# Kernel tuning notes

Measured on AMD Instinct MI355X. Metric: run time of the kernel, lower is better.

Reference implementation:

```python
"""One inference step (1 layer) of a hybrid decoder: parallel short-gated-convolution and
sliding-window GQA-with-sinks mixers sharing one combined input projection, merged by
per-channel sigmoid gates and one output projection, followed by a SwiGLU FFN.

Inputs:
  x_prompt     (BATCH, SEQ, D_MODEL)           new sequences, positions 0..SEQ-1
  x_sample     (DEC_BATCH, DEC_SEQ, D_MODEL)   new tokens at positions PAST_LEN..PAST_LEN+DEC_SEQ-1
  cache_k_win  (DEPTH, DEC_BATCH, W_BUF, N_KV_HEADS, HEAD_DIM)  last W_BUF=min(WINDOW,PAST_LEN) keys (normed, rotated)
  cache_v_win  (DEPTH, DEC_BATCH, W_BUF, N_KV_HEADS, HEAD_DIM)  last W_BUF values
  state_conv   (DEPTH, DEC_BATCH, CONV_WIDTH-1, D_CONV)          last conv input rows u = C*h
  weights (leading DEPTH axis): norm_mix, w_in, q_norm, k_norm, sinks, conv_w, w_out,
                                norm_ffn, w_gate_up, w_down
Returns tuple:
  (y_prompt (BATCH, SEQ, D_MODEL),
   y_sample (DEC_BATCH, DEC_SEQ, D_MODEL),
   prompt_k_win (DEPTH, BATCH, WINDOW, N_KV_HEADS, HEAD_DIM),
   prompt_v_win (DEPTH, BATCH, WINDOW, N_KV_HEADS, HEAD_DIM),
   prompt_conv  (DEPTH, BATCH, CONV_WIDTH-1, D_CONV),
   sample_k_win (DEPTH, DEC_BATCH, W_BUF, N_KV_HEADS, HEAD_DIM),
   sample_v_win (DEPTH, DEC_BATCH, W_BUF, N_KV_HEADS, HEAD_DIM),
   sample_conv  (DEPTH, DEC_BATCH, CONV_WIDTH-1, D_CONV))
"""
import jax, jax.numpy as jnp
from jax import lax
import numpy as np

D_MODEL = 2048
BATCH = 1
SEQ = 8192
DEPTH = 1
DEC_BATCH = 128
DEC_SEQ = 4
PAST_LEN = 8192

N_HEADS = 32
HEAD_DIM = 64
N_KV_HEADS = 4
GROUP = N_HEADS // N_KV_HEADS
D_ATTN = N_HEADS * HEAD_DIM
D_KV = N_KV_HEADS * HEAD_DIM
WINDOW = 128
BLOCK = WINDOW
D_CONV = D_MODEL
CONV_WIDTH = 3
D_FF = -(-8 * D_MODEL // (3 * 256)) * 256
ROPE_THETA = 10000.0
EPS = 1e-6
NEG_INF = -1e30
SPLIT_SIZES = (D_ATTN, D_KV, D_KV, D_CONV, D_CONV, D_CONV, D_ATTN, D_CONV)
D_IN = sum(SPLIT_SIZES)


def _rms_norm(x, g):
    x32 = x.astype(jnp.float32)
    y = x32 * lax.rsqrt(jnp.mean(x32 * x32, axis=-1, keepdims=True) + EPS)
    return (y * g.astype(jnp.float32)).astype(x.dtype)


def _rope(x, pos):
    inv = ROPE_THETA ** (-jnp.arange(0, HEAD_DIM, 2, dtype=jnp.float32) / HEAD_DIM)
    ang = pos.astype(jnp.float32)[:, None] * inv[None, :]
    cos = jnp.cos(ang)[:, None, :]
    sin = jnp.sin(ang)[:, None, :]
    x32 = x.astype(jnp.float32)
    x1, x2 = x32[..., : HEAD_DIM // 2], x32[..., HEAD_DIM // 2:]
    return jnp.concatenate([x1 * cos - x2 * sin, x2 * cos + x1 * sin], axis=-1).astype(x.dtype)


def _project(x, norm_g, w_in, q_g, k_g, pos):
    xn = _rms_norm(x, norm_g)
    z = xn @ w_in
    idx = [int(i) for i in np.cumsum(SPLIT_SIZES)[:-1]]
    q, k, v, h, b, c, ga, gc = jnp.split(z, idx, axis=-1)
    lead = x.shape[:-1]
    q = q.reshape(*lead, N_HEADS, HEAD_DIM)
    k = k.reshape(*lead, N_KV_HEADS, HEAD_DIM)
    v = v.reshape(*lead, N_KV_HEADS, HEAD_DIM)
    q = _rope(_rms_norm(q, q_g), pos)
    k = _rope(_rms_norm(k, k_g), pos)
    u = c * h
    return q, k, v, u, b, ga, gc


def _sink_attention(q, k, v, q_pos, k_pos, sinks):
    s = jnp.einsum('...qkgd,...skd->...kgqs', q, k).astype(jnp.float32) * (HEAD_DIM ** -0.5)
    rel = q_pos[..., :, None] - k_pos[..., None, :]
    valid = (rel >= 0) & (rel < WINDOW) & (k_pos[..., None, :] >= 0)
    s = jnp.where(valid[..., None, None, :, :], s, NEG_INF)
    sink = sinks.astype(jnp.float32).reshape(N_KV_HEADS, GROUP)[:, :, None, None]
    m = jnp.maximum(jnp.max(s, axis=-1, keepdims=True), sink)
    p = jnp.exp(s - m)
    p = p / (jnp.sum(p, axis=-1, keepdims=True) + jnp.exp(sink - m))
    return jnp.einsum('...kgqs,...skd->...qkgd', p.astype(v.dtype), v)


def _causal_conv(u_ext, w):
    t = u_ext.shape[1] - (CONV_WIDTH - 1)
    out = w[0] * u_ext[:, 0:t]
    for j in range(1, CONV_WIDTH):
        out = out + w[j] * u_ext[:, j:j + t]
    return out


def _merge_out(attn, conv, b, ga, gc, w_out):
    mix = jax.nn.sigmoid(ga) * attn + jax.nn.sigmoid(gc) * (b * conv)
    return mix @ w_out


def _ffn(x, norm_g, w_gate_up, w_down):
    h = _rms_norm(x, norm_g) @ w_gate_up
    g, u = jnp.split(h, 2, axis=-1)
    return (jax.nn.silu(g) * u) @ w_down


def _prompt_layer(x, norm_mix, w_in, q_norm, k_norm, sinks, conv_w, w_out, norm_ffn, w_gate_up, w_down):
    bsz, t, _ = x.shape
    pos = jnp.arange(t, dtype=jnp.int32)
    q, k, v, u, b, ga, gc = _project(x, norm_mix, w_in, q_norm, k_norm, pos)
    nb = t // BLOCK
    qb = q.reshape(bsz, nb, BLOCK, N_KV_HEADS, GROUP, HEAD_DIM)

    def band(a):
        ab = a.reshape(bsz, nb, BLOCK, N_KV_HEADS, HEAD_DIM)
        prev = jnp.pad(ab[:, :-1], ((0, 0), (1, 0), (0, 0), (0, 0), (0, 0)))
        return jnp.concatenate([prev, ab], axis=2)

    q_pos = pos.reshape(nb, BLOCK)
    k_pos = jnp.concatenate([q_pos - BLOCK, q_pos], axis=1)
    attn = _sink_attention(qb, band(k), band(v), q_pos, k_pos, sinks).reshape(bsz, t, D_ATTN)
    u_ext = jnp.pad(u, ((0, 0), (CONV_WIDTH - 1, 0), (0, 0)))
    conv = _causal_conv(u_ext, conv_w)
    y = x + _merge_out(attn, conv, b, ga, gc, w_out)
    y = y + _ffn(y, norm_ffn, w_gate_up, w_down)
    w_buf = min(WINDOW, t)
    return y, k[:, t - w_buf:], v[:, t - w_buf:], u_ext[:, -(CONV_WIDTH - 1):]


def _sample_layer(x, k_buf, v_buf, conv_buf, norm_mix, w_in, q_norm, k_norm, sinks, conv_w, w_out, norm_ffn, w_gate_up, w_down):
    nseq, t, _ = x.shape
    w_buf = k_buf.shape[1]
    pos = PAST_LEN + jnp.arange(t, dtype=jnp.int32)
    q, k, v, u, b, ga, gc = _project(x, norm_mix, w_in, q_norm, k_norm, pos)
    k_all = jnp.concatenate([k_buf.astype(k.dtype), k], axis=1)
    v_all = jnp.concatenate([v_buf.astype(v.dtype), v], axis=1)
    k_pos = jnp.concatenate([PAST_LEN - w_buf + jnp.arange(w_buf, dtype=jnp.int32), pos])
    qg = q.reshape(nseq, t, N_KV_HEADS, GROUP, HEAD_DIM)
    attn = _sink_attention(qg, k_all, v_all, pos, k_pos, sinks).reshape(nseq, t, D_ATTN)
    u_ext = jnp.concatenate([conv_buf.astype(u.dtype), u], axis=1)
    conv = _causal_conv(u_ext, conv_w)
    y = x + _merge_out(attn, conv, b, ga, gc, w_out)
    y = y + _ffn(y, norm_ffn, w_gate_up, w_down)
    return y, k_all[:, -w_buf:], v_all[:, -w_buf:], u_ext[:, -(CONV_WIDTH - 1):]


def setup_inputs(seed: int = 0) -> dict:
    key = jax.random.key(seed)
    ks = jax.random.split(key, 16)
    f32 = jnp.float32
    w_buf = min(WINDOW, PAST_LEN)
    nrm = lambda k, shape: jax.random.normal(k, shape, dtype=f32)
    return {
        'x_prompt': nrm(ks[0], (BATCH, SEQ, D_MODEL)),
        'x_sample': nrm(ks[1], (DEC_BATCH, DEC_SEQ, D_MODEL)),
        'cache_k_win': nrm(ks[2], (DEPTH, DEC_BATCH, w_buf, N_KV_HEADS, HEAD_DIM)),
        'cache_v_win': nrm(ks[3], (DEPTH, DEC_BATCH, w_buf, N_KV_HEADS, HEAD_DIM)),
        'state_conv': nrm(ks[4], (DEPTH, DEC_BATCH, CONV_WIDTH - 1, D_CONV)),
        'norm_mix': 1.0 + 0.1 * nrm(ks[5], (DEPTH, D_MODEL)),
        'w_in': nrm(ks[6], (DEPTH, D_MODEL, D_IN)) * D_MODEL ** -0.5,
        'q_norm': 1.0 + 0.1 * nrm(ks[7], (DEPTH, HEAD_DIM)),
        'k_norm': 1.0 + 0.1 * nrm(ks[8], (DEPTH, HEAD_DIM)),
        'sinks': 0.5 * nrm(ks[9], (DEPTH, N_HEADS)),
        'conv_w': nrm(ks[10], (DEPTH, CONV_WIDTH, D_CONV)) * CONV_WIDTH ** -0.5,
        'w_out': nrm(ks[11], (DEPTH, D_ATTN, D_MODEL)) * D_ATTN ** -0.5,
        'norm_ffn': 1.0 + 0.1 * nrm(ks[12], (DEPTH, D_MODEL)),
        'w_gate_up': nrm(ks[13], (DEPTH, D_MODEL, 2 * D_FF)) * D_MODEL ** -0.5,
        'w_down': nrm(ks[14], (DEPTH, D_FF, D_MODEL)) * D_FF ** -0.5,
    }


def reference(x_prompt, x_sample, cache_k_win, cache_v_win, state_conv, norm_mix, w_in, q_norm, k_norm, sinks, conv_w, w_out, norm_ffn, w_gate_up, w_down):
    yp, ys = x_prompt, x_sample
    pk, pv, pc, sk, sv, sc = [], [], [], [], [], []
    for l in range(DEPTH):
        params = (norm_mix[l], w_in[l], q_norm[l], k_norm[l], sinks[l], conv_w[l],
                  w_out[l], norm_ffn[l], w_gate_up[l], w_down[l])
        yp, k_new, v_new, c_new = _prompt_layer(yp, *params)
        pk.append(k_new); pv.append(v_new); pc.append(c_new)
        ys, k_s, v_s, c_s = _sample_layer(ys, cache_k_win[l], cache_v_win[l], state_conv[l], *params)
        sk.append(k_s); sv.append(v_s); sc.append(c_s)
    return (yp, ys, jnp.stack(pk), jnp.stack(pv), jnp.stack(pc), jnp.stack(sk), jnp.stack(sv), jnp.stack(sc))
```

## Files before the change

kernel.hip:

```cpp
#include <hip/hip_runtime.h>
#include <hip/hip_cooperative_groups.h>
#include <cstdio>
namespace cg = cooperative_groups;
#define REP_P0 1
#define REP_P1 1
#define REP_P2 1
#define REP_P3 1
#define REP_P4 1
#define REP_SYNC 0

#define LAS __attribute__((address_space(3)))
#define DI __device__ __forceinline__
typedef unsigned short bf16_t;
typedef short bf16x8 __attribute__((ext_vector_type(8)));
typedef short s16x4 __attribute__((ext_vector_type(4)));
typedef float f32x4 __attribute__((ext_vector_type(4)));
typedef float f32x16 __attribute__((ext_vector_type(16)));
typedef unsigned u32x4 __attribute__((ext_vector_type(4)));
typedef unsigned u32x2 __attribute__((ext_vector_type(2)));

constexpr int DM = 2048, TP = 8192, TS = 512, MT = TP + TS, DIN = 12800, DFF = 5632, NGU = 2 * DFF;
constexpr float EPS = 1e-6f;
constexpr int NPOS = 8196;
constexpr size_t O_YP = 0, O_YS = (size_t)TP * DM, O_PK = O_YS + (size_t)TS * DM, O_PV = O_PK + 32768, O_PC = O_PV + 32768,
// ... 213 lines not shown

DI unsigned bperm(int src4, unsigned v) { return (unsigned)__builtin_amdgcn_ds_bpermute(src4, (int)v); }
DI u32x2 perm2(int src4, u32x2 v) { u32x2 r; r.x = bperm(src4, v.x); r.y = bperm(src4, v.y); return r; }
DI f32x4 perm4(int src4, f32x4 v) { f32x4 r; r[0] = __uint_as_float(bperm(src4, __float_as_uint(v[0]))); r[1] = __uint_as_float(bperm(src4, __float_as_uint(v[1])));
    r[2] = __uint_as_float(bperm(src4, __float_as_uint(v[2]))); r[3] = __uint_as_float(bperm(src4, __float_as_uint(v[3]))); return r; }

struct Epi1 {
    bf16_t *Q, *Kb, *Vb, *U, *BG, *SGA; const float *qg, *kg, *cosT, *sinT; float* out;
    DI void side_kv(float* pwin, float* swin, int row, int col, f32x4 v) const {
        if (row >= TP - 128 && row < TP) *(f32x4*)(pwin + (size_t)(row - (TP - 128)) * 256 + col) = v;
        if (row >= TP) { const int b = (row - TP) >> 2, i = (row - TP) & 3; *(f32x4*)(swin + (size_t)b * 32768 + (size_t)(124 + i) * 256 + col) = v; }
    }
    DI void operator()(const AccT& acc, const pg8::Unit& u, int wr, int wc, int fr, int fq) const {
        asm volatile("" : "+v"(fr), "+v"(fq));
        const int lane = fr + 16 * fq, tr = lane >> 2, tq = lane & 3, src4 = (tr + 16 * tq) * 4;
        const int pn = u.pn, row0 = u.pm * 256 + wr * 64 + fr, rowT0 = u.pm * 256 + wr * 64 + tr;
        const bool side = u.pm >= 31;
        if (pn < 9) {
            const float* g = pn < 8 ? qg : kg;
            f32x4 gv[2][2];
#pragma unroll
            for (int bj = 0; bj < 2; ++bj)
#pragma unroll
                for (int n = 0; n < 2; ++n) gv[bj][n] = *(const f32x4*)(g + 32 * bj + 16 * n + 4 * fq);
#pragma unroll
            for (int aim = 0; aim < 4; ++aim) {
                const int ai = aim >> 1, mh = (aim & 1) * 2;
                f32x4 cs[4][2], sn[4][2];
#pragma unroll
                for (int m = mh; m < mh + 2; ++m) {
                    const int row = row0 + 128 * ai + 16 * m;
                    const int pos = row < TP ? row : TP + ((row - TP) & 3);
#pragma unroll
                    for (int n = 0; n < 2; ++n) { cs[m][n] = *(const f32x4*)(cosT + (size_t)pos * 32 + 16 * n + 4 * fq); sn[m][n] = *(const f32x4*)(sinT + (size_t)pos * 32 + 16 * n + 4 * fq); }
                }
#pragma unroll
                for (int m = mh; m < mh + 2; ++m) {
                    const int rowT = rowT0 + 128 * ai + 16 * m;
                    float ssq = 0.f;
#pragma unroll
                    for (int bj = 0; bj < 2; ++bj)
#pragma unroll
                        for (int n = 0; n < 2; ++n) { const f32x4 x = acc[ai][bj][m][n]; ssq += (x[0] * x[0] + x[1] * x[1]) + (x[2] * x[2] + x[3] * x[3]); }
                    ssq += __shfl_xor(ssq, 16); ssq += __shfl_xor(ssq, 32);
                    const float rs = __builtin_amdgcn_rsqf(ssq * (1.0f / 64.0f) + EPS);
#pragma unroll
                    for (int n = 0; n < 2; ++n) {
                        const f32x4 y1 = acc[ai][0][m][n] * rs * gv[0][n], y2 = acc[ai][1][m][n] * rs * gv[1][n];
                        const f32x4 o1 = y1 * cs[m][n] - y2 * sn[m][n], o2 = y2 * cs[m][n] + y1 * sn[m][n];
                        const int d = 16 * n + 4 * tq;
                        const u32x2 w1 = perm2(src4, pk4(o1)), w2 = perm2(src4, pk4(o2));
                        if (pn < 8) {
                            bf16_t* qp = Q + (size_t)rowT * DM + (4 * pn + wc) * 64 + d;
                            *(u32x2*)qp = w1; *(u32x2*)(qp + 32) = w2;
                        } else {
                            bf16_t* kp = Kb + (size_t)rowT * 256 + wc * 64 + d;
                            *(u32x2*)kp = w1; *(u32x2*)(kp + 32) = w2;
                            if (side) { const f32x4 t1 = perm4(src4, o1), t2 = perm4(src4, o2);
                                side_kv(out + O_PK, out + O_SK, rowT, wc * 64 + d, t1); side_kv(out + O_PK, out + O_SK, rowT, wc * 64 + d + 32, t2); }
                        }
                    }
                }
            }
        } else if (pn == 9) {
#pragma unroll
            for (int ai = 0; ai < 2; ++ai)
#pragma unroll
                for (int m = 0; m < 4; ++m) {
                    const int rowT = rowT0 + 128 * ai + 16 * m;
#pragma unroll
                    for (int bj = 0; bj < 2; ++bj)
#pragma unroll
                        for (int n = 0; n < 2; ++n) { const int col = 128 * bj + 32 * wc + 16 * n + 4 * tq; const f32x4 v = acc[ai][bj][m][n];
                            *(u32x2*)(Vb + (size_t)rowT * 256 + col) = perm2(src4, pk4(v));
                            if (side) side_kv(out + O_PV, out + O_SV, rowT, col, perm4(src4, v)); }
                }
        } else if (pn < 26) {
            const int t = pn - 10;
#pragma unroll
            for (int ai = 0; ai < 2; ++ai)
#pragma unroll
                for (int m = 0; m < 4; ++m) {
                    const int rowT = rowT0 + 128 * ai + 16 * m;
#pragma unroll
                    for (int n = 0; n < 2; ++n) { const int col = 128 * t + 32 * wc + 16 * n + 4 * tq; const f32x4 v = acc[ai][0][m][n] * acc[ai][1][m][n];
                        *(u32x2*)(U + (size_t)rowT * DM + col) = perm2(src4, pk4(v));
                        if (side) { const f32x4 vt = perm4(src4, v);
                            if (rowT >= TP - 2 && rowT < TP) *(f32x4*)(out + O_PC + (size_t)(rowT - (TP - 2)) * DM + col) = vt;
                            if (rowT >= TP && ((rowT - TP) & 3) >= 2) { const int b = (rowT - TP) >> 2, i = (rowT - TP) & 3; *(f32x4*)(out + O_SC + (size_t)b * 4096 + (size_t)(i - 2) * DM + col) = vt; } } }
                }
        } else if (pn < 42) {
            const int t = pn - 26;
#pragma unroll
            for (int ai = 0; ai < 2; ++ai)
#pragma unroll
                for (int m = 0; m < 4; ++m) {
                    const int rowT = rowT0 + 128 * ai + 16 * m;
#pragma unroll
                    for (int n = 0; n < 2; ++n) { const int col = 128 * t + 32 * wc + 16 * n + 4 * tq; const f32x4 b = acc[ai][0][m][n], gc = acc[ai][1][m][n];
                        f32x4 v; v[0] = b[0] * sigmoidf_(gc[0]); v[1] = b[1] * sigmoidf_(gc[1]); v[2] = b[2] * sigmoidf_(gc[2]); v[3] = b[3] * sigmoidf_(gc[3]);
                        *(u32x2*)(BG + (size_t)rowT * DM + col) = perm2(src4, pk4(v)); }
                }
        } else {
#pragma unroll
            for (int ai = 0; ai < 2; ++ai)
#pragma unroll
                for (int m = 0; m < 4; ++m) {
                    const int rowT = rowT0 + 128 * ai + 16 * m;
#pragma unroll
                    for (int bj = 0; bj < 2; ++bj)
#pragma unroll
                        for (int n = 0; n < 2; ++n) { const int col = 256 * (pn - 42) + 128 * bj + 32 * wc + 16 * n + 4 * tq; const f32x4 a = acc[ai][bj][m][n];
                            f32x4 v; v[0] = sigmoidf_(a[0]); v[1] = sigmoidf_(a[1]); v[2] = sigmoidf_(a[2]); v[3] = sigmoidf_(a[3]);
                            *(u32x2*)(SGA + (size_t)rowT * DM + col) = perm2(src4, pk4(v)); }
                }
        }
    }
};

struct Epi3 {
    const float *xp, *xs, *gffn; float* Y; bf16_t* A2; float* SSQ;
    DI void operator()(const AccT& acc, const pg8::Unit& u, int wr, int wc, int fr, int fq) const {
        asm volatile("" : "+v"(fr), "+v"(fq));
        const int lane = fr + 16 * fq, tr = lane >> 2, tq = lane & 3, src4 = (tr + 16 * tq) * 4;
        const int rowT0 = u.pm * 256 + wr * 64 + tr, colT0 = u.pn * 256 + wc * 32 + 4 * tq;
        const float* xb = u.pm < 32 ? xp : xs - (size_t)TP * DM;
        f32x4 gv[2][2];
#pragma unroll
        for (int bj = 0; bj < 2; ++bj)
#pragma unroll
            for (int n = 0; n < 2; ++n) gv[bj][n] = *(const f32x4*)(gffn + colT0 + 128 * bj + 16 * n);
#pragma unroll
        for (int aim = 0; aim < 4; ++aim) {
            const int ai = aim >> 1, mh = (aim & 1) * 2;
            f32x4 xv[4][2][2];
#pragma unroll
            for (int m = mh; m < mh + 2; ++m)
#pragma unroll
                for (int bj = 0; bj < 2; ++bj)
#pragma unroll
                    for (int n = 0; n < 2; ++n) xv[m][bj][n] = *(const f32x4*)(xb + (size_t)(rowT0 + 128 * ai + 16 * m) * DM + colT0 + 128 * bj + 16 * n);
#pragma unroll
            for (int m = mh; m < mh + 2; ++m) {
                const int rowT = rowT0 + 128 * ai + 16 * m; float ssq = 0.f;
#pragma unroll
                for (int bj = 0; bj < 2; ++bj)
#pragma unroll
                    for (int n = 0; n < 2; ++n) { const size_t off = (size_t)rowT * DM + colT0 + 128 * bj + 16 * n;
                        const f32x4 y = xv[m][bj][n] + perm4(src4, acc[ai][bj][m][n]);
                        ssq += (y[0] * y[0] + y[1] * y[1]) + (y[2] * y[2] + y[3] * y[3]);
                        *(f32x4*)(Y + off) = y; *(u32x2*)(A2 + off) = pk4(y * gv[bj][n]); }
                ssq += __shfl_xor(ssq, 1); ssq += __shfl_xor(ssq, 2);
                if (tq == 0) SSQ[(size_t)rowT * 32 + u.pn * 4 + wc] = ssq;
            }
        }
    }
};

struct Epi4 {
    const float* SSQ; bf16_t* HID;
    DI void operator()(const AccT& acc, const pg8::Unit& u, int wr, int wc, int fr, int fq) const {
        asm volatile("" : "+v"(fr), "+v"(fq));
        const int lane = fr + 16 * fq, tr = lane >> 2, tq = lane & 3, src4 = (tr + 16 * tq) * 4;
        const int row0 = u.pm * 256 + wr * 64 + fr, rowT0 = u.pm * 256 + wr * 64 + tr, colT0 = u.pn * 128 + wc * 32 + 4 * tq;
#pragma unroll
        for (int ai = 0; ai < 2; ++ai) {
            f32x4 sp[4][2];
#pragma unroll
            for (int m = 0; m < 4; ++m) { const f32x4* q = (const f32x4*)(SSQ + (size_t)(row0 + 128 * ai + 16 * m) * 32 + 8 * fq); sp[m][0] = q[0]; sp[m][1] = q[1]; }
#pragma unroll
            for (int m = 0; m < 4; ++m) {
                const int rowT = rowT0 + 128 * ai + 16 * m;
                const f32x4 s4 = sp[m][0] + sp[m][1];
                float ss = (s4[0] + s4[1]) + (s4[2] + s4[3]);
                ss += __shfl_xor(ss, 16); ss += __shfl_xor(ss, 32);
                const float rstd = __builtin_amdgcn_rsqf(ss * (1.0f / DM) + EPS);
#pragma unroll
                for (int n = 0; n < 2; ++n) { const f32x4 g = acc[ai][0][m][n] * rstd, up = acc[ai][1][m][n] * rstd;
                    f32x4 h; h[0] = g[0] * sigmoidf_(g[0]) * up[0]; h[1] = g[1] * sigmoidf_(g[1]) * up[1]; h[2] = g[2] * sigmoidf_(g[2]) * up[2]; h[3] = g[3] * sigmoidf_(g[3]) * up[3];
                    *(u32x2*)(HID + (size_t)rowT * DFF + colT0 + 16 * n) = perm2(src4, pk4(h)); }
            }
        }
    }
};

struct Epi5 {
    float* Y;
    DI void operator()(const AccT& acc, const pg8::Unit& u, int wr, int wc, int fr, int fq) const {
        asm volatile("" : "+v"(fr), "+v"(fq));
        const int lane = fr + 16 * fq, tr = lane >> 2, tq = lane & 3, src4 = (tr + 16 * tq) * 4;
        const int rowT0 = u.pm * 256 + wr * 64 + tr, colT0 = u.pn * 256 + wc * 32 + 4 * tq;
#pragma unroll
        for (int aim = 0; aim < 4; ++aim) {
            const int ai = aim >> 1, mh = (aim & 1) * 2;
            f32x4 yv[4][2][2];
#pragma unroll
            for (int m = mh; m < mh + 2; ++m)
#pragma unroll
                for (int bj = 0; bj < 2; ++bj)
#pragma unroll
                    for (int n = 0; n < 2; ++n) yv[m][bj][n] = *(const f32x4*)(Y + (size_t)(rowT0 + 128 * ai + 16 * m) * DM + colT0 + 128 * bj + 16 * n);
#pragma unroll
            for (int m = mh; m < mh + 2; ++m)
#pragma unroll
                for (int bj = 0; bj < 2; ++bj)
#pragma unroll
                    for (int n = 0; n < 2; ++n) *(f32x4*)(Y + (size_t)(rowT0 + 128 * ai + 16 * m) * DM + colT0 + 128 * bj + 16 * n) = yv[m][bj][n] + perm4(src4, acc[ai][bj][m][n]);
        }
    }
};

DI void p0_transpose_item(const float* W, int K, int N, bf16_t* WT, int src_n0, int dst_n0, int k0, LAS float* scr, int lane) {
#pragma unroll 8
    for (int i = 0; i < 32; ++i) { const int kk = 2 * i + (lane >> 5); scr[kk * 33 + (lane & 31)] = W[(size_t)(k0 + kk) * N + src_n0 + (lane & 31)]; }
    asm volatile("s_waitcnt lgkmcnt(0)" ::: "memory");
    const int c = lane & 7;
#pragma unroll
    for (int j = 0; j < 4; ++j) { const int n = (lane >> 3) + 8 * j; const LAS float* s = scr + (8 * c) * 33 + n;
        u32x4 o; o.x = pk2(s[0 * 33], s[1 * 33]); o.y = pk2(s[2 * 33], s[3 * 33]); o.z = pk2(s[4 * 33], s[5 * 33]); o.w = pk2(s[6 * 33], s[7 * 33]);
        *(u32x4*)(WT + (size_t)(dst_n0 + n) * K + k0 + 8 * c) = o; }
    asm volatile("s_waitcnt lgkmcnt(0)" ::: "memory");
}

DI void p0_prologue(const Params& p, LAS unsigned char* lds, int wid, int lane) {
    LAS float* scr = (LAS float*)(lds + wid * 8704);
    const int gw = blockIdx.x * 8 + wid, NGW = gridDim.x * 8;
    bf16_t* WinT = (bf16_t*)(p.ws + WS_WIN); bf16_t* WoutT = (bf16_t*)(p.ws + WS_WOUT); bf16_t* WguT = (bf16_t*)(p.ws + WS_WGU); bf16_t* WdnT = (bf16_t*)(p.ws + WS_WDN);
    constexpr int I_IN = (DM / 64) * (DIN / 32), I_OUT = (DM / 64) * (DM / 32), I_GU = (DM / 64) * (NGU / 32), I_DN = (DFF / 64) * (DM / 32);
    constexpr int NITEMS = I_IN + I_OUT + I_GU + I_DN;
    for (int it = gw; it < NITEMS; it += NGW) {
        int r = it;
        if (r < I_IN) { const int nblk = DIN / 32, kb = r / nblk, nb = r % nblk; p0_transpose_item(p.w_in, DM, DIN, WinT, src_col_in(32 * nb), 32 * nb, 64 * kb, scr, lane); continue; } r -= I_IN;
        if (r < I_OUT) { const int nblk = DM / 32, kb = r / nblk, nb = r % nblk; p0_transpose_item(p.w_out, DM, DM, WoutT, 32 * nb, 32 * nb, 64 * kb, scr, lane); continue; } r -= I_OUT;
        if (r < I_GU) { const int nblk = NGU / 32, kb = r / nblk, nb = r % nblk; p0_transpose_item(p.w_gu, DM, NGU, WguT, src_col_gu(32 * nb), 32 * nb, 64 * kb, scr, lane); continue; } r -= I_GU;
        { const int nblk = DM / 32, kb = r / nblk, nb = r % nblk; p0_transpose_item(p.w_dn, DFF, DM, WdnT, 32 * nb, 32 * nb, 64 * kb, scr, lane); }
    }
    bf16_t* XN = (bf16_t*)(p.ws + WS_XN);
    for (int m = gw; m < MT; m += NGW) {
        const float* xrow = m < TP ? p.xp + (size_t)m * DM : p.xs + (size_t)(m - TP) * DM;
        const f32x4* xr = (const f32x4*)xrow + lane; f32x4 v[8]; float s = 0.f;
#pragma unroll
        for (int j = 0; j < 8; ++j) { v[j] = xr[64 * j]; s += (v[j][0] * v[j][0] + v[j][1] * v[j][1]) + (v[j][2] * v[j][2] + v[j][3] * v[j][3]); }
        const float rstd = 1.0f / sqrtf(wave_sum(s) * (1.0f / DM) + EPS);
        u32x2* o8 = (u32x2*)(XN + (size_t)m * DM) + lane;
#pragma unroll
        for (int j = 0; j < 8; ++j) { const f32x4 gv = ((const f32x4*)p.norm_mix)[64 * j + lane]; o8[64 * j] = pk4(v[j] * rstd * gv); }
    }
    float* cosT = (float*)(p.ws + WS_COS); float* sinT = (float*)(p.ws + WS_SIN);
    const int gt = blockIdx.x * 512 + threadIdx.x, GT = gridDim.x * 512;
    for (int idx = gt; idx < NPOS * 32; idx += GT) {
        const int pos = idx >> 5, i = idx & 31;
        const float inv = __builtin_amdgcn_exp2f(-(float)i * (13.287712379549449f / 32.0f));
        const float ang = (float)pos * inv;
        const double rev = (double)ang * 0.15915494309189535; const float fr = (float)(rev - __builtin_floor(rev));
        cosT[idx] = __builtin_amdgcn_cosf(fr); sinT[idx] = __builtin_amdgcn_sinf(fr);
    }
    for (int idx = gt; idx < 128 * 7936; idx += GT) {
        const int b = idx / 7936, e = idx - b * 7936;
        ((f32x4*)(p.out + O_SK + (size_t)b * 32768))[e] = ((const f32x4*)(p.ck + (size_t)b * 32768 + 1024))[e];
        ((f32x4*)(p.out + O_SV + (size_t)b * 32768))[e] = ((const f32x4*)(p.cv + (size_t)b * 32768 + 1024))[e];
    }
}

#define MFMA32(a, b, c) __builtin_amdgcn_mfma_f32_32x32x16_bf16((a), (b), (c), 0, 0, 0)
DI int crow(int reg, int h) { return (reg & 3) + 8 * (reg >> 2) + 4 * h; }
DI bf16x8 pack8(const f32x16& x, int s) {
    u32x4 p; p.x = pk2(x[8 * s], x[8 * s + 1]); p.y = pk2(x[8 * s + 2], x[8 * s + 3]); p.z = pk2(x[8 * s + 4], x[8 * s + 5]); p.w = pk2(x[8 * s + 6], x[8 * s + 7]);
    return __builtin_bit_cast(bf16x8, p);
}
DI bf16x8 cvt8(f32x4 a, f32x4 b) { u32x4 p; p.x = pk2(a[0], a[1]); p.y = pk2(a[2], a[3]); p.z = pk2(b[0], b[1]); p.w = pk2(b[2], b[3]); return __builtin_bit_cast(bf16x8, p); }

constexpr int KS_STRIDE = 72, VT_STRIDE = 260, VT_OFF = 256 * KS_STRIDE * 2;

template <bool SAMPLE>
DI void attn_chunk(const Params& p, LAS unsigned char* lds, int qb, int c, int kvh, int head_w, int b_s, int lane) {
    const bf16_t* Q = (const bf16_t*)(p.ws + WS_Q); const bf16_t* Kb = (const bf16_t*)(p.ws + WS_K); const bf16_t* Vb = (const bf16_t*)(p.ws + WS_V);
    const bf16_t* U = (const bf16_t*)(p.ws + WS_U); const bf16_t* BG = (const bf16_t*)(p.ws + WS_BG); const bf16_t* SGA = (const bf16_t*)(p.ws + WS_SGA);
    bf16_t* MIX = (bf16_t*)(p.ws + WS_MIX);
    const int r = lane & 31, g = lane >> 5;
    int tok, head, itok = 0;
    if (SAMPLE) { itok = r >> 3; head = kvh * 8 + (r & 7); tok = TP + 4 * b_s + itok; }
    else { head = head_w; tok = 128 * qb + 32 * c + r; }
    const LAS bf16_t* Ks = (const LAS bf16_t*)lds; const LAS bf16_t* Vt = (const LAS bf16_t*)(lds + VT_OFF);
    bf16x8 qf[4];
#pragma unroll
    for (int ks = 0; ks < 4; ++ks) qf[ks] = *(const bf16x8*)(Q + (size_t)tok * DM + head * 64 + 16 * ks + 8 * g);
    f32x16 s[5];
#pragma unroll
    for (int kbr = 0; kbr < 5; ++kbr) {
#pragma unroll
        for (int i = 0; i < 16; ++i) s[kbr][i] = 0.f;
#pragma unroll
        for (int ks = 0; ks < 4; ++ks) {
            bf16x8 a;
            if (SAMPLE) {
                if (kbr < 4) { const float* kp = p.ck + ((size_t)(b_s * 128 + 32 * kbr + r) * 4 + kvh) * 64 + 16 * ks + 8 * g; a = cvt8(*(const f32x4*)kp, *(const f32x4*)(kp + 4)); }
                else { u32x4 z = (u32x4){0u, 0u, 0u, 0u}; if (r < 4) z = *(const u32x4*)(Kb + (size_t)(TP + 4 * b_s + r) * 256 + kvh * 64 + 16 * ks + 8 * g); a = __builtin_bit_cast(bf16x8, z); }
            } else a = *(const LAS bf16x8*)(Ks + (32 * (c + kbr) + r) * KS_STRIDE + 16 * ks + 8 * g);
            s[kbr] = MFMA32(a, qf[ks], s[kbr]);
        }
    }
    const float sc = 0.125f * 1.44269504089f;
    const float sink2 = p.sinks[head] * 1.44269504089f;
    float mx = sink2;
#pragma unroll
    for (int kbr = 0; kbr < 5; ++kbr)
#pragma unroll
        for (int i = 0; i < 16; ++i) {
            const int kr = crow(i, g); bool valid;
            if (SAMPLE) valid = kbr < 4 ? (32 * kbr + kr > itok) : (kr <= itok);
            else { valid = kbr == 0 ? (kr > r) : (kbr == 4 ? (kr <= r) : true); if (qb == 0 && c + kbr < 4) valid = false; }
            const float t = valid ? s[kbr][i] * sc : -1e30f; s[kbr][i] = t; mx = fmaxf(mx, t);
        }
    mx = fmaxf(mx, __shfl_xor(mx, 32));
    float sum = 0.f;
#pragma unroll
    for (int kbr = 0; kbr < 5; ++kbr)
#pragma unroll
        for (int i = 0; i < 16; ++i) { const float e = __builtin_amdgcn_exp2f(s[kbr][i] - mx); s[kbr][i] = e; sum += e; }
    sum += __shfl_xor(sum, 32);
    const float inv = 1.0f / (sum + __builtin_amdgcn_exp2f(sink2 - mx));
    f32x16 o[2];
#pragma unroll
    for (int dt = 0; dt < 2; ++dt)
#pragma unroll
        for (int i = 0; i < 16; ++i) o[dt][i] = 0.f;
#pragma unroll
    for (int kbr = 0; kbr < 5; ++kbr)
#pragma unroll
        for (int kk = 0; kk < 2; ++kk) {
            const bf16x8 pb = pack8(s[kbr], kk);
#pragma unroll
            for (int dt = 0; dt < 2; ++dt) {
                bf16x8 a; const int d = 32 * dt + r;
                if (SAMPLE) {
                    if (kbr < 4) { float f[8];
#pragma unroll
                        for (int j = 0; j < 8; ++j) { const int key = 32 * kbr + 16 * kk + 8 * (j >> 2) + 4 * g + (j & 3); f[j] = p.cv[((size_t)(b_s * 128 + key) * 4 + kvh) * 64 + d]; }
                        a = cvt8((f32x4){f[0], f[1], f[2], f[3]}, (f32x4){f[4], f[5], f[6], f[7]});
                    } else { u32x4 z = (u32x4){0u, 0u, 0u, 0u};
                        if (kk == 0 && g == 0) { const bf16_t* vp = Vb + (size_t)(TP + 4 * b_s) * 256 + kvh * 64 + d; z.x = (unsigned)vp[0] | ((unsigned)vp[256] << 16); z.y = (unsigned)vp[512] | ((unsigned)vp[768] << 16); }
                        a = __builtin_bit_cast(bf16x8, z); }
                } else {
                    const LAS bf16_t* vp = Vt + d * VT_STRIDE + 32 * (c + kbr) + 16 * kk + 4 * g;
                    const s16x4 lo = *(const LAS s16x4*)vp, hi = *(const LAS s16x4*)(vp + 8);
                    a = __builtin_shufflevector(lo, hi, 0, 1, 2, 3, 4, 5, 6, 7);
                }
                o[dt] = MFMA32(a, pb, o[dt]);
            }
        }
#pragma unroll
    for (int dt = 0; dt < 2; ++dt)
#pragma unroll
        for (int i4 = 0; i4 < 4; ++i4) {
            const int col = head * 64 + 32 * dt + 8 * i4 + 4 * g;
            const f32x4 at = (f32x4){o[dt][4 * i4], o[dt][4 * i4 + 1], o[dt][4 * i4 + 2], o[dt][4 * i4 + 3]} * inv;
            const size_t off = (size_t)tok * DM + col;
            const f32x4 sga = unpk4(*(const u32x2*)(SGA + off)), bg = unpk4(*(const u32x2*)(BG + off)), u0 = unpk4(*(const u32x2*)(U + off));
            f32x4 u1, u2;
            if (SAMPLE) {
                u1 = itok >= 1 ? unpk4(*(const u32x2*)(U + off - DM)) : *(const f32x4*)(p.sconv + (size_t)b_s * 4096 + DM + col);
                u2 = itok >= 2 ? unpk4(*(const u32x2*)(U + off - 2 * DM)) : *(const f32x4*)(p.sconv + (size_t)b_s * 4096 + (size_t)itok * DM + col);
            } else {
                u1 = tok >= 1 ? unpk4(*(const u32x2*)(U + off - DM)) : (f32x4){0.f, 0.f, 0.f, 0.f};
                u2 = tok >= 2 ? unpk4(*(const u32x2*)(U + off - 2 * DM)) : (f32x4){0.f, 0.f, 0.f, 0.f};
            }
            const f32x4 w0 = *(const f32x4*)(p.conv_w + col), w1 = *(const f32x4*)(p.conv_w + DM + col), w2 = *(const f32x4*)(p.conv_w + 2 * DM + col);
            const f32x4 conv = w0 * u2 + w1 * u1 + w2 * u0;
            *(u32x2*)(MIX + off) = pk4(sga * at + bg * conv);
        }
}

DI void p2_attention(const Params& p, LAS unsigned char* lds, int tid, int wid, int lane) {
    const bf16_t* Kb = (const bf16_t*)(p.ws + WS_K); const bf16_t* Vb = (const bf16_t*)(p.ws + WS_V);
    LAS bf16_t* Ks = (LAS bf16_t*)lds; LAS bf16_t* Vt = (LAS bf16_t*)(lds + VT_OFF);
    for (int item = blockIdx.x; item < 256; item += gridDim.x) {
        const int qb = item >> 2, kvh = item & 3;
        __syncthreads();
#pragma unroll
        for (int i = 0; i < 4; ++i) {
            const int e = tid + 512 * i, row = e >> 3, c8 = e & 7, tok = 128 * (qb - 1) + row;
            u32x4 kv = (u32x4){0u, 0u, 0u, 0u}, vv = (u32x4){0u, 0u, 0u, 0u};
            if (tok >= 0) { kv = *(const u32x4*)(Kb + (size_t)tok * 256 + kvh * 64 + 8 * c8); vv = *(const u32x4*)(Vb + (size_t)tok * 256 + kvh * 64 + 8 * c8); }
            *(LAS u32x4*)(Ks + row * KS_STRIDE + 8 * c8) = kv;
#pragma unroll
            for (int jj = 0; jj < 8; ++jj) Vt[(8 * c8 + jj) * VT_STRIDE + row] = (bf16_t)(vv[jj >> 1] >> (16 * (jj & 1)));
        }
        __syncthreads();
        for (int c = 0; c < 4; ++c) attn_chunk<false>(p, lds, qb, c, kvh, kvh * 8 + wid, 0, lane);
    }
    if (wid < 2)
        for (int it = blockIdx.x * 2 + wid; it < 512; it += gridDim.x * 2) attn_chunk<true>(p, lds, 0, 0, it & 3, 0, it >> 2, lane);
}

constexpr int LDS_BYTES = pg8::STAGE_BYTES + 16;

__global__ void __launch_bounds__(512, 2) fwd_megakernel(Params p) {
    extern __shared__ __attribute__((aligned(16))) unsigned char lds_raw[];
    LAS unsigned char* lds = (LAS unsigned char*)lds_raw;
    cg::grid_group grid = cg::this_grid();
    if (p.never) grid.sync();
    if (threadIdx.x < 4) ((LAS unsigned*)(lds + pg8::STAGE_BYTES))[threadIdx.x] = 0u;
    __syncthreads();
    const XcdBarrier xb = xcd_barrier_post((unsigned*)(p.ws + WS_BAR), (volatile LAS unsigned*)(lds + pg8::STAGE_BYTES));
    const int tid = threadIdx.x, wid = __builtin_amdgcn_readfirstlane(tid >> 6), lane = tid & 63;
    const int G = gridDim.x, bid = blockIdx.x;
    unsigned char* ws = p.ws;

    for (int rep = 0; rep < REP_P0; ++rep) p0_prologue(p, lds, wid, lane);
    for (int rep = 0; rep < REP_SYNC; ++rep) xcd_barrier(xb);
    xcd_barrier(xb);
    {
        pg8::Gemm g{(const bf16_t*)(ws + WS_XN), (const bf16_t*)(ws + WS_WIN), MT, DIN, DM}; pg8::StaticOrder S; S.init(MT, DIN, G, bid);
        Epi1 E{(bf16_t*)(ws + WS_Q), (bf16_t*)(ws + WS_K), (bf16_t*)(ws + WS_V), (bf16_t*)(ws + WS_U), (bf16_t*)(ws + WS_BG), (bf16_t*)(ws + WS_SGA),
               p.q_norm, p.k_norm, (const float*)(ws + WS_COS), (const float*)(ws + WS_SIN), p.out};
        for (int rep = 0; rep < REP_P1; ++rep) pg8::gemm_phase<Epi1>(lds, g, S, E);
    }
    xcd_barrier(xb);
    for (int rep = 0; rep < REP_P2; ++rep) p2_attention(p, lds, tid, wid, lane);
    xcd_barrier(xb);
    {
        pg8::Gemm g{(const bf16_t*)(ws + WS_MIX), (const bf16_t*)(ws + WS_WOUT), MT, DM, DM}; pg8::StaticOrder S; S.init(MT, DM, G, bid);
        Epi3 E{p.xp, p.xs, p.norm_ffn, p.out, (bf16_t*)(ws + WS_A2), (float*)(ws + WS_SSQ)};
        for (int rep = 0; rep < REP_P3; ++rep) pg8::gemm_phase<Epi3>(lds, g, S, E);
    }
    xcd_barrier(xb);
    {
        pg8::Gemm g{(const bf16_t*)(ws + WS_A2), (const bf16_t*)(ws + WS_WGU), MT, NGU, DM}; pg8::StaticOrder S; S.init(MT, NGU, G, bid);
        Epi4 E{(const float*)(ws + WS_SSQ), (bf16_t*)(ws + WS_HID)};
        for (int rep = 0; rep < REP_P4; ++rep) pg8::gemm_phase<Epi4>(lds, g, S, E);
    }
    xcd_barrier(xb);
    {
        pg8::Gemm g{(const bf16_t*)(ws + WS_HID), (const bf16_t*)(ws + WS_WDN), MT, DM, DFF}; pg8::StaticOrder S; S.init(MT, DM, G, bid);
        Epi5 E{p.out};
        pg8::gemm_phase<Epi5>(lds, g, S, E);
    }
}

extern "C" void kernel_launch(void* const* d_in, const int* in_sizes, int n_in, void* d_out, int out_size, void* d_ws, size_t ws_size, hipStream_t stream) {
    static int grid = 0;
    if (!grid) {
        int dev = 0, cus = 0, per_cu = 0;
        (void)hipGetDevice(&dev);
        (void)hipDeviceGetAttribute(&cus, hipDeviceAttributeMultiprocessorCount, dev);
        (void)hipFuncSetAttribute((const void*)fwd_megakernel, hipFuncAttributeMaxDynamicSharedMemorySize, LDS_BYTES);
        (void)hipOccupancyMaxActiveBlocksPerMultiprocessor(&per_cu, (const void*)fwd_megakernel, 512, LDS_BYTES);
        if (per_cu < 1) per_cu = 1;
        grid = cus * per_cu;
        if (ws_size < WS_END) fprintf(stderr, "kernel_launch: workspace too small (%zu < %zu)\n", ws_size, (size_t)WS_END);
    }
    Params p{};
    p.xp = (const float*)d_in[0]; p.xs = (const float*)d_in[1]; p.ck = (const float*)d_in[2]; p.cv = (const float*)d_in[3]; p.sconv = (const float*)d_in[4];
    p.norm_mix = (const float*)d_in[5]; p.w_in = (const float*)d_in[6]; p.q_norm = (const float*)d_in[7]; p.k_norm = (const float*)d_in[8]; p.sinks = (const float*)d_in[9];
    p.conv_w = (const float*)d_in[10]; p.w_out = (const float*)d_in[11]; p.norm_ffn = (const float*)d_in[12]; p.w_gu = (const float*)d_in[13]; p.w_dn = (const float*)d_in[14];
    p.out = (float*)d_out; p.ws = (unsigned char*)d_ws;
    p.never = 0;
    (void)hipMemsetAsync((char*)d_ws + WS_BAR, 0, 16384, stream);
    void* args[] = {&p};
    hipError_t e = hipLaunchCooperativeKernel((const void*)fwd_megakernel, dim3(grid), dim3(512), args, LDS_BYTES, stream);
    if (e != hipSuccess) fprintf(stderr, "cooperative launch failed: %s (grid %d)\n", hipGetErrorString(e), grid);
}
```

Baseline: 1.351 ms.

## Dynamically schedule attention chunks and split out gated-conv epilogue in attention phase

```diff
diff --git a/kernel.hip b/kernel.hip
--- a/kernel.hip
+++ b/kernel.hip
@@ -539,7 +539,7 @@
     }
     const float sc = 0.125f * 1.44269504089f;
     const float sink2 = p.sinks[head] * 1.44269504089f;
-    float mx = sink2;
+    float mraw = -1e30f;
 #pragma unroll
     for (int kbr = 0; kbr < 5; ++kbr)
 #pragma unroll
@@ -547,14 +547,15 @@
             const int kr = crow(i, g); bool valid;
             if (SAMPLE) valid = kbr < 4 ? (32 * kbr + kr > itok) : (kr <= itok);
             else { valid = kbr == 0 ? (kr > r) : (kbr == 4 ? (kr <= r) : true); if (qb == 0 && c + kbr < 4) valid = false; }
-            const float t = valid ? s[kbr][i] * sc : -1e30f; s[kbr][i] = t; mx = fmaxf(mx, t);
-        }
-    mx = fmaxf(mx, __shfl_xor(mx, 32));
+            const float t = valid ? s[kbr][i] : -1e30f; s[kbr][i] = t; mraw = fmaxf(mraw, t);
+        }
+    mraw = fmaxf(mraw, __shfl_xor(mraw, 32));
+    const float mx = fmaxf(mraw * sc, sink2);
     float sum = 0.f;
 #pragma unroll
     for (int kbr = 0; kbr < 5; ++kbr)
 #pragma unroll
-        for (int i = 0; i < 16; ++i) { const float e = __builtin_amdgcn_exp2f(s[kbr][i] - mx); s[kbr][i] = e; sum += e; }
+        for (int i = 0; i < 16; ++i) { const float e = __builtin_amdgcn_exp2f(__builtin_fmaf(s[kbr][i], sc, -mx)); s[kbr][i] = e; sum += e; }
     sum += __shfl_xor(sum, 32);
     const float inv = 1.0f / (sum + __builtin_amdgcn_exp2f(sink2 - mx));
     f32x16 o[2];
@@ -586,31 +587,48 @@
                 o[dt] = MFMA32(a, pb, o[dt]);
             }
         }
-#pragma unroll
-    for (int dt = 0; dt < 2; ++dt)
+    if (!SAMPLE) {
+#pragma unroll
+        for (int dt = 0; dt < 2; ++dt)
+#pragma unroll
+            for (int i4 = 0; i4 < 4; ++i4) {
+                const int col = head * 64 + 32 * dt + 8 * i4 + 4 * g;
+                const f32x4 at = (f32x4){o[dt][4 * i4], o[dt][4 * i4 + 1], o[dt][4 * i4 + 2], o[dt][4 * i4 + 3]} * inv;
+                *(u32x2*)(MIX + (size_t)tok * DM + col) = pk4(at);
+            }
+        return;
+    }
+#pragma unroll
+    for (int dt = 0; dt < 2; ++dt) {
+        u32x2 lsga[4], lbg[4], lu0[4]; f32x4 lu1[4], lu2[4], w0[4], w1[4], w2[4];
 #pragma unroll
         for (int i4 = 0; i4 < 4; ++i4) {
-            const int col = head * 64 + 32 * dt + 8 * i4 + 4 * g;
+            const int col = head * 64 + 32 * dt + 8 * i4 + 4 * g; const size_t off = (size_t)tok * DM + col;
+            lsga[i4] = *(const u32x2*)(SGA + off); lbg[i4] = *(const u32x2*)(BG + off); lu0[i4] = *(const u32x2*)(U + off);
+            lu1[i4] = itok >= 1 ? unpk4(*(const u32x2*)(U + off - DM)) : *(const f32x4*)(p.sconv + (size_t)b_s * 4096 + DM + col);
+            lu2[i4] = itok >= 2 ? unpk4(*(const u32x2*)(U + off - 2 * DM)) : *(const f32x4*)(p.sconv + (size_t)b_s * 4096 + (size_t)itok * DM + col);
+            w0[i4] = *(const f32x4*)(p.conv_w + col); w1[i4] = *(const f32x4*)(p.conv_w + DM + col); w2[i4] = *(const f32x4*)(p.conv_w + 2 * DM + col);
+        }
+#pragma unroll
+        for (int i4 = 0; i4 < 4; ++i4) {
+            const int col = head * 64 + 32 * dt + 8 * i4 + 4 * g; const size_t off = (size_t)tok * DM + col;
             const f32x4 at = (f32x4){o[dt][4 * i4], o[dt][4 * i4 + 1], o[dt][4 * i4 + 2], o[dt][4 * i4 + 3]} * inv;
-            const size_t off = (size_t)tok * DM + col;
-            const f32x4 sga = unpk4(*(const u32x2*)(SGA + off)), bg = unpk4(*(const u32x2*)(BG + off)), u0 = unpk4(*(const u32x2*)(U + off));
-            f32x4 u1, u2;
-            if (SAMPLE) {
-                u1 = itok >= 1 ? unpk4(*(const u32x2*)(U + off - DM)) : *(const f32x4*)(p.sconv + (size_t)b_s * 4096 + DM + col);
-                u2 = itok >= 2 ? unpk4(*(const u32x2*)(U + off - 2 * DM)) : *(const f32x4*)(p.sconv + (size_t)b_s * 4096 + (size_t)itok * DM + col);
-            } else {
-                u1 = tok >= 1 ? unpk4(*(const u32x2*)(U + off - DM)) : (f32x4){0.f, 0.f, 0.f, 0.f};
-                u2 = tok >= 2 ? unpk4(*(const u32x2*)(U + off - 2 * DM)) : (f32x4){0.f, 0.f, 0.f, 0.f};
-            }
-            const f32x4 w0 = *(const f32x4*)(p.conv_w + col), w1 = *(const f32x4*)(p.conv_w + DM + col), w2 = *(const f32x4*)(p.conv_w + 2 * DM + col);
-            const f32x4 conv = w0 * u2 + w1 * u1 + w2 * u0;
-            *(u32x2*)(MIX + off) = pk4(sga * at + bg * conv);
-        }
-}
-
+            const f32x4 conv = w0[i4] * lu2[i4] + w1[i4] * lu1[i4] + w2[i4] * unpk4(lu0[i4]);
+            *(u32x2*)(MIX + off) = pk4(unpk4(lsga[i4]) * at + unpk4(lbg[i4]) * conv);
+        }
+    }
+}
+
+DI void unpk8(u32x4 w, f32x4& lo, f32x4& hi) { lo = (f32x4){bf_lo(w.x), bf_hi(w.x), bf_lo(w.y), bf_hi(w.y)}; hi = (f32x4){bf_lo(w.z), bf_hi(w.z), bf_lo(w.w), bf_hi(w.w)}; }
+
+constexpr int P2_CNT_OFF = 120000;
 DI void p2_attention(const Params& p, LAS unsigned char* lds, int tid, int wid, int lane) {
     const bf16_t* Kb = (const bf16_t*)(p.ws + WS_K); const bf16_t* Vb = (const bf16_t*)(p.ws + WS_V);
+    const bf16_t* U = (const bf16_t*)(p.ws + WS_U); const bf16_t* BG = (const bf16_t*)(p.ws + WS_BG); const bf16_t* SGA = (const bf16_t*)(p.ws + WS_SGA);
+    bf16_t* MIX = (bf16_t*)(p.ws + WS_MIX);
     LAS bf16_t* Ks = (LAS bf16_t*)lds; LAS bf16_t* Vt = (LAS bf16_t*)(lds + VT_OFF);
+    LAS unsigned* cnt = (LAS unsigned*)(lds + P2_CNT_OFF);
+    int samp_next = blockIdx.x * 2;
     for (int item = blockIdx.x; item < 256; item += gridDim.x) {
         const int qb = item >> 2, kvh = item & 3;
         __syncthreads();
@@ -623,11 +641,50 @@
 #pragma unroll
             for (int jj = 0; jj < 8; ++jj) Vt[(8 * c8 + jj) * VT_STRIDE + row] = (bf16_t)(vv[jj >> 1] >> (16 * (jj & 1)));
         }
+        if (tid == 0) *cnt = 0u;
         __syncthreads();
-        for (int c = 0; c < 4; ++c) attn_chunk<false>(p, lds, qb, c, kvh, kvh * 8 + wid, 0, lane);
-    }
-    if (wid < 2)
-        for (int it = blockIdx.x * 2 + wid; it < 512; it += gridDim.x * 2) attn_chunk<true>(p, lds, 0, 0, it & 3, 0, it >> 2, lane);
+        const int ns = (samp_next < 512) ? ((samp_next + 1 < 512) ? 2 : 1) : 0;
+        for (;;) {
+            unsigned t = 0; if (lane == 0) t = __hip_atomic_fetch_add(cnt, 1u, __ATOMIC_RELAXED, __HIP_MEMORY_SCOPE_WORKGROUP);
+            t = __builtin_amdgcn_readfirstlane(t);
+            if ((int)t >= ns + 32) break;
+            if ((int)t < ns) { const int it = samp_next + (int)t; attn_chunk<true>(p, lds, 0, 0, it & 3, 0, it >> 2, lane); }
+            else { const int pc = (int)t - ns; attn_chunk<false>(p, lds, qb, pc & 3, kvh, kvh * 8 + (pc >> 2), 0, lane); }
+        }
+        samp_next += gridDim.x * 2;
+        asm volatile("s_waitcnt vmcnt(0)" ::: "memory");
+        __syncthreads();
+        __builtin_amdgcn_fence(__ATOMIC_ACQUIRE, "agent");
+        {
+            const int c8 = tid & 63, rbase = tid >> 6, col = kvh * 512 + 8 * c8;
+            f32x4 w[3][2];
+#pragma unroll
+            for (int k = 0; k < 3; ++k) { w[k][0] = *(const f32x4*)(p.conv_w + k * DM + col); w[k][1] = *(const f32x4*)(p.conv_w + k * DM + col + 4); }
+#pragma unroll
+            for (int ib = 0; ib < 4; ++ib) {
+                u32x4 la[4], ls[4], lb[4], l0[4], l1[4], l2[4];
+#pragma unroll
+                for (int ii = 0; ii < 4; ++ii) {
+                    const int tok = 128 * qb + rbase + 8 * (4 * ib + ii); const size_t off = (size_t)tok * DM + col;
+                    la[ii] = *(const u32x4*)(MIX + off); ls[ii] = *(const u32x4*)(SGA + off); lb[ii] = *(const u32x4*)(BG + off); l0[ii] = *(const u32x4*)(U + off);
+                    l1[ii] = (u32x4){0u, 0u, 0u, 0u}; l2[ii] = (u32x4){0u, 0u, 0u, 0u};
+                    if (tok >= 1) l1[ii] = *(const u32x4*)(U + off - DM);
+                    if (tok >= 2) l2[ii] = *(const u32x4*)(U + off - 2 * DM);
+                }
+#pragma unroll
+                for (int ii = 0; ii < 4; ++ii) {
+                    const int tok = 128 * qb + rbase + 8 * (4 * ib + ii); const size_t off = (size_t)tok * DM + col;
+                    f32x4 a0, a1, s0, s1, b0, b1, x0, x1, y0, y1, z0, z1;
+                    unpk8(la[ii], a0, a1); unpk8(ls[ii], s0, s1); unpk8(lb[ii], b0, b1); unpk8(l0[ii], x0, x1); unpk8(l1[ii], y0, y1); unpk8(l2[ii], z0, z1);
+                    const f32x4 m0 = s0 * a0 + b0 * (w[0][0] * z0 + w[1][0] * y0 + w[2][0] * x0);
+                    const f32x4 m1 = s1 * a1 + b1 * (w[0][1] * z1 + w[1][1] * y1 + w[2][1] * x1);
+                    u32x4 o; o.x = pk2(m0[0], m0[1]); o.y = pk2(m0[2], m0[3]); o.z = pk2(m1[0], m1[1]); o.w = pk2(m1[2], m1[3]);
+                    *(u32x4*)(MIX + off) = o;
+                }
+            }
+        }
+    }
+    for (int it = samp_next + (wid & 1); it < 512 && wid < 2; it += gridDim.x * 2) attn_chunk<true>(p, lds, 0, 0, it & 3, 0, it >> 2, lane);
 }
 
 constexpr int LDS_BYTES = pg8::STAGE_BYTES + 16;
```

New measurement: 1.304 ms. 1.04x faster.
